# Kernel tuning notes

Hardware: AMD Instinct MI355X
Metric: run time of the kernel (lower is better)

The kernel has to match this reference:

```python
"""Hybrid diffusion / flow-matching backbone: 2 trunk layers over latent tokens with a context prefix.

Layer 0 (even): bidirectional S5 state-space head groups + Conformer convolution head groups,
one combined input projection, outputs concatenated into one output projection.
Layer 1 (odd): multi-scale centred pooling mixer (PoolFormer style, 4 channel groups).
Every layer: squared-ReLU MLP. adaLN-style shift/scale/gate from SiLU(c) (latent) or SiLU(c_ctx) (context).

Inputs:  x (BATCH, SEQ, D_MODEL), c (BATCH, D_MODEL), ctx (BATCH, CTX_LEN, D_MODEL), c_ctx (D_MODEL,), parameters.
Output:  (BATCH, SEQ, D_MODEL) latent stream after the final RMSNorm.
"""
import math
import jax, jax.numpy as jnp
from jax import lax

D_MODEL = 1024
BATCH = 1
SEQ = 16384
DEPTH = 2

GRID_W = 64
CTX_LEN = 256
N_EVEN = (DEPTH + 1) // 2
N_ODD = DEPTH // 2
S5_WIDTH = D_MODEL // 2
S5_H = 16
S5_GROUPS = S5_WIDTH // S5_H
S5_P = 64
CONV_WIDTH = D_MODEL - S5_WIDTH
CONV_K = 31
IN_EVEN = S5_WIDTH + 2 * CONV_WIDTH
POOL_WINDOWS = (2, 4, 8, 16)
POOL_GROUPS = len(POOL_WINDOWS)
POOL_CH = D_MODEL // POOL_GROUPS
D_FF = 4 * D_MODEL
N_MOD = 6
EPS = 1e-6
DT_MIN = 1e-3
DT_MAX = 1e-1
LAMBDA_RE_MAX = -1e-4


def rms_norm(x, g):
    xf = x.astype(jnp.float32)
    y = xf * lax.rsqrt(jnp.mean(xf * xf, axis=-1, keepdims=True) + EPS)
    return (y * g.astype(jnp.float32)).astype(x.dtype)


def layer_norm(x, g, b):
    xf = x.astype(jnp.float32)
    xc = xf - jnp.mean(xf, axis=-1, keepdims=True)
    var = jnp.mean(xc * xc, axis=-1, keepdims=True)
    y = xc * lax.rsqrt(var + EPS) * g.astype(jnp.float32) + b.astype(jnp.float32)
    return y.astype(x.dtype)


def modulate(h, shift, scale):
    return h * (1 + scale[:, None]) + shift[:, None]


def ada_mod(cvec, w, b, dtype):
    m = jax.nn.silu(cvec.astype(jnp.float32)) @ w.astype(jnp.float32) + b.astype(jnp.float32)
    return jnp.split(m.astype(dtype), N_MOD, axis=-1)


def grid_pos_embed(rows, dtype):
    row = jnp.repeat(jnp.arange(rows, dtype=jnp.float32), GRID_W)
    col = jnp.tile(jnp.arange(GRID_W, dtype=jnp.float32), rows)
    quarter = D_MODEL // 4
    omega = 1.0 / (10000.0 ** (jnp.arange(quarter, dtype=jnp.float32) / quarter))
    def emb(pos):
        ang = pos[:, None] * omega[None, :]
        return jnp.concatenate([jnp.sin(ang), jnp.cos(ang)], axis=-1)
    return jnp.concatenate([emb(row), emb(col)], axis=-1).astype(dtype)


def s5_discretize(lam_re, lam_im, log_step, b_re, b_im, c_re, c_im):
    lam = lax.complex(jnp.minimum(lam_re.astype(jnp.float32), LAMBDA_RE_MAX), lam_im.astype(jnp.float32))
    dt = jnp.exp(log_step.astype(jnp.float32))[:, None]
    lam_bar = jnp.exp(lam * dt)
    b = lax.complex(b_re.astype(jnp.float32), b_im.astype(jnp.float32))
    b_bar = ((lam_bar - 1.0) / lam)[..., None] * b
    cm = lax.complex(c_re.astype(jnp.float32), c_im.astype(jnp.float32))
    return lam_bar, b_bar, cm


def _ssm_combine(left, right):
    a_l, b_l = left
    a_r, b_r = right
    return a_r * a_l, a_r * b_l + b_r


def s5_scan(ug, lam_bar, b_bar, cm, s0):
    bu = jnp.einsum('blgh,gph->blgp', ug.astype(jnp.complex64), b_bar)
    bu = bu.at[:, 0].add(lam_bar[None] * s0)
    a = jnp.broadcast_to(lam_bar, bu.shape)
    _, states = lax.associative_scan(_ssm_combine, (a, bu), axis=1)
    y = jnp.einsum('blgp,ghp->blgh', states, cm).real
    return y, states[:, -1]


def even_mixer(h, ep, s0_f, s0_b):
    (w_in, w_out, lam_re, lam_im, log_step, b_re, b_im, c_re, c_im,
     d_skip, w_glu, conv_w, conv_b, ln_g, ln_b) = ep
    bsz, length, _ = h.shape
    z = h @ w_in
    u = z[..., :S5_WIDTH]
    v = z[..., S5_WIDTH:S5_WIDTH + CONV_WIDTH]
    gt = z[..., S5_WIDTH + CONV_WIDTH:]
    uf = u.astype(jnp.float32)
    ug = uf.reshape(bsz, length, S5_GROUPS, S5_H)
    lb_f, bb_f, cm_f = s5_discretize(lam_re[0], lam_im[0], log_step[0], b_re[0], b_im[0], c_re[0], c_im[0])
    lb_b, bb_b, cm_b = s5_discretize(lam_re[1], lam_im[1], log_step[1], b_re[1], b_im[1], c_re[1], c_im[1])
    y_f, s_f = s5_scan(ug, lb_f, bb_f, cm_f, s0_f)
    y_b, s_b = s5_scan(jnp.flip(ug, axis=1), lb_b, bb_b, cm_b, s0_b)
    ya = (y_f + jnp.flip(y_b, axis=1)).reshape(bsz, length, S5_WIDTH) + d_skip.astype(jnp.float32) * uf
    ya = jax.nn.gelu(ya)
    ya = ya * jax.nn.sigmoid(ya @ w_glu.astype(jnp.float32))
    vb = v * jax.nn.sigmoid(gt)
    vb = lax.conv_general_dilated(vb, conv_w.astype(vb.dtype)[:, None, :], window_strides=(1,),
                                  padding=[(CONV_K // 2, CONV_K // 2)],
                                  dimension_numbers=('NWC', 'WIO', 'NWC'),
                                  feature_group_count=CONV_WIDTH) + conv_b
    vb = jax.nn.silu(layer_norm(vb, ln_g, ln_b))
    y = jnp.concatenate([ya.astype(h.dtype), vb], axis=-1) @ w_out
    return y, s_f, s_b


def centred_mean_minus_self(xg, win):
    bsz, length, ch = xg.shape
    left = win // 2
    right = win - 1 - left
    cs = jnp.concatenate([jnp.zeros((bsz, 1, ch), xg.dtype), jnp.cumsum(xg, axis=1)], axis=1)
    t = jnp.arange(length)
    lo = jnp.maximum(t - left, 0)
    hi = jnp.minimum(t + right, length - 1)
    s = jnp.take(cs, hi + 1, axis=1) - jnp.take(cs, lo, axis=1)
    cnt = (hi - lo + 1).astype(jnp.float32)[None, :, None]
    return s / cnt - xg


def pool_mixer(h, pool_w, pool_b, pool_scale):
    hf = h.astype(jnp.float32)
    outs = []
    for gi, win in enumerate(POOL_WINDOWS):
        hg = hf[..., gi * POOL_CH:(gi + 1) * POOL_CH]
        pg = centred_mean_minus_self(hg, win)
        outs.append(pg @ pool_w[gi].astype(jnp.float32) + pool_b[gi].astype(jnp.float32))
    y = jnp.concatenate(outs, axis=-1) * pool_scale.astype(jnp.float32)
    return y.astype(h.dtype)


def sq_relu_mlp(h, w1, w2):
    return jnp.square(jax.nn.relu(h @ w1)) @ w2


def setup_inputs(seed: int = 0) -> dict:
    key = jax.random.key(seed)
    ks = jax.random.split(key, 32)
    f32 = jnp.float32
    def nrm(k, shape, s):
        return jax.random.normal(k, shape, f32) * s
    n_idx = jnp.arange(S5_P, dtype=f32)
    return {
        'x': nrm(ks[0], (BATCH, SEQ, D_MODEL), 1.0),
        'c': nrm(ks[1], (BATCH, D_MODEL), 1.0),
        'ctx': nrm(ks[2], (BATCH, CTX_LEN, D_MODEL), 1.0),
        'c_ctx': nrm(ks[3], (D_MODEL,), 1.0),
        'w_ada': nrm(ks[4], (DEPTH, D_MODEL, N_MOD * D_MODEL), 0.5 * D_MODEL ** -0.5),
        'b_ada': nrm(ks[5], (DEPTH, N_MOD * D_MODEL), 0.02),
        'norm_mix_g': 1.0 + nrm(ks[6], (DEPTH, D_MODEL), 0.02),
        'norm_mlp_g': 1.0 + nrm(ks[7], (DEPTH, D_MODEL), 0.02),
        'w_in': nrm(ks[8], (N_EVEN, D_MODEL, IN_EVEN), D_MODEL ** -0.5),
        'w_out': nrm(ks[9], (N_EVEN, D_MODEL, D_MODEL), D_MODEL ** -0.5),
        's5_lam_re': -0.5 + nrm(ks[10], (N_EVEN, 2, S5_GROUPS, S5_P), 0.01),
        's5_lam_im': math.pi * n_idx + nrm(ks[11], (N_EVEN, 2, S5_GROUPS, S5_P), 0.01),
        's5_log_step': jax.random.uniform(ks[12], (N_EVEN, 2, S5_GROUPS), f32,
                                          minval=math.log(DT_MIN), maxval=math.log(DT_MAX)),
        's5_b_re': nrm(ks[13], (N_EVEN, 2, S5_GROUPS, S5_P, S5_H), (2 * S5_H) ** -0.5),
        's5_b_im': nrm(ks[14], (N_EVEN, 2, S5_GROUPS, S5_P, S5_H), (2 * S5_H) ** -0.5),
        's5_c_re': nrm(ks[15], (N_EVEN, 2, S5_GROUPS, S5_H, S5_P), S5_P ** -0.5),
        's5_c_im': nrm(ks[16], (N_EVEN, 2, S5_GROUPS, S5_H, S5_P), S5_P ** -0.5),
        's5_d': nrm(ks[17], (N_EVEN, S5_WIDTH), 0.5),
        's5_w_glu': nrm(ks[18], (N_EVEN, S5_WIDTH, S5_WIDTH), S5_WIDTH ** -0.5),
        'conv_w': nrm(ks[19], (N_EVEN, CONV_K, CONV_WIDTH), CONV_K ** -0.5),
        'conv_b': nrm(ks[20], (N_EVEN, CONV_WIDTH), 0.02),
        'conv_ln_g': 1.0 + nrm(ks[21], (N_EVEN, CONV_WIDTH), 0.02),
        'conv_ln_b': nrm(ks[22], (N_EVEN, CONV_WIDTH), 0.02),
        'pool_w': nrm(ks[23], (N_ODD, POOL_GROUPS, POOL_CH, POOL_CH), POOL_CH ** -0.5),
        'pool_b': nrm(ks[24], (N_ODD, POOL_GROUPS, POOL_CH), 0.02),
        'pool_scale': 1.0 + nrm(ks[25], (N_ODD, D_MODEL), 0.1),
        'mlp_w1': nrm(ks[26], (DEPTH, D_MODEL, D_FF), D_MODEL ** -0.5),
        'mlp_w2': nrm(ks[27], (DEPTH, D_FF, D_MODEL), D_FF ** -0.5),
        'final_g': 1.0 + nrm(ks[28], (D_MODEL,), 0.02),
    }


def reference(x, c, ctx, c_ctx, w_ada, b_ada, norm_mix_g, norm_mlp_g, w_in, w_out,
              s5_lam_re, s5_lam_im, s5_log_step, s5_b_re, s5_b_im, s5_c_re, s5_c_im,
              s5_d, s5_w_glu, conv_w, conv_b, conv_ln_g, conv_ln_b,
              pool_w, pool_b, pool_scale, mlp_w1, mlp_w2, final_g):
    bsz, length, _ = x.shape
    ROWS = length // GRID_W
    h = x + grid_pos_embed(ROWS, x.dtype)[None]
    hc = ctx
    for i in range(DEPTH):
        j = i // 2
        ctx_next = i < DEPTH - 1
        sh1, sc1, g1, sh2, sc2, g2 = ada_mod(c, w_ada[i], b_ada[i], h.dtype)
        n_x = modulate(rms_norm(h, norm_mix_g[i]), sh1, sc1)
        if i % 2 == 0 or ctx_next:
            csh1, csc1, cg1, csh2, csc2, cg2 = ada_mod(c_ctx[None], w_ada[i], b_ada[i], hc.dtype)
            n_c = modulate(rms_norm(hc, norm_mix_g[i]), csh1, csc1)
        if i % 2 == 0:
            ep = (w_in[j], w_out[j], s5_lam_re[j], s5_lam_im[j], s5_log_step[j],
                  s5_b_re[j], s5_b_im[j], s5_c_re[j], s5_c_im[j], s5_d[j], s5_w_glu[j],
                  conv_w[j], conv_b[j], conv_ln_g[j], conv_ln_b[j])
            zeros = jnp.zeros((hc.shape[0], S5_GROUPS, S5_P), jnp.complex64)
            y_c, s_f, s_b = even_mixer(n_c, ep, zeros, zeros)
            y_x, _, _ = even_mixer(n_x, ep, s_f, s_b)
        else:
            y_x = pool_mixer(n_x, pool_w[j], pool_b[j], pool_scale[j])
            if ctx_next:
                y_c = pool_mixer(n_c, pool_w[j], pool_b[j], pool_scale[j])
        h = h + g1[:, None] * y_x
        h = h + g2[:, None] * sq_relu_mlp(modulate(rms_norm(h, norm_mlp_g[i]), sh2, sc2), mlp_w1[i], mlp_w2[i])
        if ctx_next:
            hc = hc + cg1[:, None] * y_c
            hc = hc + cg2[:, None] * sq_relu_mlp(modulate(rms_norm(hc, norm_mlp_g[i]), csh2, csc2), mlp_w1[i], mlp_w2[i])
    return rms_norm(h, final_g)
```

## Files before the change

### kernel.hip

```cpp
#include <hip/hip_runtime.h>
#include <hip/hip_cooperative_groups.h>
#include <cstdio>
namespace cg = cooperative_groups;

#define LAS __attribute__((address_space(3)))
typedef unsigned short bf16_t;
typedef short bf16x8 __attribute__((ext_vector_type(8)));
typedef float f32x4 __attribute__((ext_vector_type(4)));
typedef float f32x2 __attribute__((ext_vector_type(2)));
typedef unsigned u32x4 __attribute__((ext_vector_type(4)));
typedef unsigned u32x2 __attribute__((ext_vector_type(2)));

constexpr int L = 16384, D = 1024, NCTX = 256, MROWS = L + NCTX, DFF = 4096;
constexpr int TCH = 32;
constexpr int NCH = L / TCH;
constexpr int UGR = 768, UGK = 768;
constexpr int NTHR = 512, NWAVES = 8;
constexpr int LDS_BYTES = 136 * 1024;
constexpr int XCD_BAR_WORDS_C = 3456;
constexpr int LDS_BARST_OFF = LDS_BYTES - 16;

constexpr size_t WS_WIN = 0;
constexpr size_t WS_WOUT = WS_WIN + (size_t)1536 * 1024 * 2;
constexpr size_t WS_WGLU = WS_WOUT + (size_t)1024 * 1024 * 2;
// ... 81 lines not shown
        __builtin_amdgcn_global_load_lds((const unsigned*)((const char*)(gbase) + (voff)[_i]), (LAS unsigned*)(lds + (bufoff) + ldsw + _i * 8192), 16, 0, 0); } while (0)
#define PG8_LDA(dst, b, h) do { _Pragma("unroll") for (int m = 0; m < 4; ++m) _Pragma("unroll") for (int k = 0; k < 2; ++k) dst[m][k] = *(const LAS bf16x8*)(lds + PG8_SA(b, h) + aoff + m * 2048 + k * 1024); } while (0)
#define PG8_LDB(dst, b, h) do { _Pragma("unroll") for (int n = 0; n < 2; ++n) _Pragma("unroll") for (int k = 0; k < 2; ++k) dst[n][k] = *(const LAS bf16x8*)(lds + PG8_SB(b, h) + boff + n * 2048 + k * 1024); } while (0)
#define PG8_MMA(ai, bj, At, Bt) do { __builtin_amdgcn_s_setprio(1); _Pragma("unroll") for (int m = 0; m < 4; ++m) _Pragma("unroll") for (int n = 0; n < 2; ++n) _Pragma("unroll") for (int k = 0; k < 2; ++k) \
        acc[ai][bj][m][n] = __builtin_amdgcn_mfma_f32_16x16x32_bf16(Bt[n][k], At[m][k], acc[ai][bj][m][n], 0, 0, 0); __builtin_amdgcn_s_setprio(0); } while (0)
#define PG8_WAIT_V(n) asm volatile("s_waitcnt vmcnt(" #n ")" ::: "memory")
#define PG8_WAIT_L(n) asm volatile("s_waitcnt lgkmcnt(" #n ")" ::: "memory")
#define PG8_BAR __builtin_amdgcn_s_barrier()
#define PG8_SCHED __builtin_amdgcn_sched_barrier(0)
    Unit cur, nxt; int ui = 0;
    if (!S.next(0, cur)) return;
    f32x4 acc[2][2][4][2];
#pragma unroll
    for (int a = 0; a < 2; ++a)
#pragma unroll
        for (int b = 0; b < 2; ++b)
#pragma unroll
            for (int m = 0; m < 4; ++m)
#pragma unroll
                for (int n = 0; n < 2; ++n) acc[a][b][m][n] = (f32x4){0.f, 0.f, 0.f, 0.f};
    bf16x8 At[4][2], B0[2][2], B1[2][2];
    const char* cA = (const char*)g.A + (size_t)cur.g * g.sA * 2 + (size_t)cur.pm * tstepA; const char* cB = (const char*)g.Bt + (size_t)cur.g * g.sB * 2 + (size_t)cur.pn * tstepB;
    PG8_STAGE(PG8_SB(0, 0), cB, voffB); PG8_STAGE(PG8_SA(0, 0), cA, voffA); PG8_STAGE(PG8_SB(0, 1), cB + hstepB, voffB); PG8_STAGE(PG8_SA(0, 1), cA + hstepA, voffA);
    if (wr == 1) PG8_BAR;
    PG8_WAIT_V(4); PG8_BAR;
    PG8_STAGE(PG8_SB(1, 0), cB + kstep, voffB); PG8_STAGE(PG8_SA(1, 0), cA + kstep, voffA); PG8_STAGE(PG8_SB(1, 1), cB + hstepB + kstep, voffB);
    PG8_WAIT_V(6); PG8_BAR;
    for (;;) {
        const bool has_next = S.next(ui + 1, nxt);
        const char* nA = has_next ? (const char*)g.A + (size_t)nxt.g * g.sA * 2 + (size_t)nxt.pm * tstepA : cA;
        const char* nB = has_next ? (const char*)g.Bt + (size_t)nxt.g * g.sB * 2 + (size_t)nxt.pn * tstepB : cB;
        for (int t = 0; t < nt; t += 2) {
            const bool last = (t == nt - 2);
            const char* a1 = cA + (size_t)(t + 1) * kstep;
            const char* a2 = last ? nA : cA + (size_t)(t + 2) * kstep; const char* b2 = last ? nB : cB + (size_t)(t + 2) * kstep;
            const char* a3 = a2 + kstep; const char* b3 = b2 + kstep;
            PG8_LDB(B0, 0, 0); PG8_SCHED; PG8_LDA(At, 0, 0); PG8_STAGE(PG8_SA(1, 1), a1 + hstepA, voffA);
            PG8_WAIT_L(8); PG8_BAR; PG8_WAIT_L(0); PG8_MMA(0, 0, At, B0); PG8_BAR; PG8_SCHED;
            PG8_LDB(B1, 0, 1); PG8_STAGE(PG8_SB(0, 0), b2, voffB);
            PG8_BAR; PG8_WAIT_L(0); PG8_MMA(0, 1, At, B1); PG8_BAR;
            PG8_LDA(At, 0, 1); PG8_STAGE(PG8_SA(0, 0), a2, voffA);
            PG8_BAR; PG8_WAIT_L(0); PG8_MMA(1, 0, At, B0); PG8_BAR; PG8_SCHED;
            PG8_STAGE(PG8_SB(0, 1), b2 + hstepB, voffB);
            PG8_WAIT_V(6); PG8_BAR; PG8_MMA(1, 1, At, B1); PG8_BAR;
            PG8_LDB(B0, 1, 0); PG8_SCHED; PG8_LDA(At, 1, 0); PG8_STAGE(PG8_SA(0, 1), a2 + hstepA, voffA);
            PG8_WAIT_L(8); PG8_BAR; PG8_WAIT_L(0); PG8_MMA(0, 0, At, B0); PG8_BAR; PG8_SCHED;
            PG8_LDB(B1, 1, 1); PG8_STAGE(PG8_SB(1, 0), b3, voffB);
            PG8_BAR; PG8_WAIT_L(0); PG8_MMA(0, 1, At, B1); PG8_BAR;
            PG8_LDA(At, 1, 1); PG8_STAGE(PG8_SA(1, 0), a3, voffA);
            PG8_BAR; PG8_WAIT_L(0); PG8_MMA(1, 0, At, B0); PG8_BAR; PG8_SCHED;
            PG8_STAGE(PG8_SB(1, 1), b3 + hstepB, voffB);
            PG8_WAIT_V(6); PG8_BAR; PG8_MMA(1, 1, At, B1); PG8_BAR;
        }
        E(acc, cur, wr, wc, fr, fq);
        if (!has_next) break;
#pragma unroll
        for (int a = 0; a < 2; ++a)
#pragma unroll
            for (int b = 0; b < 2; ++b)
#pragma unroll
                for (int m = 0; m < 4; ++m)
#pragma unroll
                    for (int n = 0; n < 2; ++n) acc[a][b][m][n] = (f32x4){0.f, 0.f, 0.f, 0.f};
        cur = nxt; cA = nA; cB = nB; ++ui;
    }
    PG8_WAIT_V(0);
    if (wr == 0) PG8_BAR;
    PG8_BAR;
#undef PG8_SA
#undef PG8_SB
#undef PG8_STAGE
#undef PG8_LDA
#undef PG8_LDB
#undef PG8_MMA
#undef PG8_WAIT_V
#undef PG8_WAIT_L
#undef PG8_BAR
#undef PG8_SCHED
}

#define EPI_ROWS_BEGIN  _Pragma("unroll") for (int ai = 0; ai < 2; ++ai) _Pragma("unroll") for (int m = 0; m < 4; ++m) { const int row = row0 + ai * HALF + m * 16;
#define EPI_ROWS_END asm volatile("" ::: "memory"); }
#define EPI_ROWS_END2 if (m & 1) asm volatile("" ::: "memory"); }
typedef const f32x4 (&AccRef)[2][2][4][2];

struct EpiWin {
    static constexpr bool PERM = true; bf16_t* UG; bf16_t* ZVG;
    __device__ __forceinline__ void operator()(AccRef acc, const Unit& u, int wr, int wc, int fr, int fq) const {
        const int row0 = u.pm * BM + wr * 64 + fr, colb = u.pn * BM + wc * 32 + 8 * fq;
        EPI_ROWS_BEGIN
#pragma unroll
            for (int bj = 0; bj < 2; ++bj) { const int col = colb + bj * HALF; const f32x4 v0 = acc[ai][bj][m][0], v1 = acc[ai][bj][m][1];
                u32x4 w; w.x = cvt_pk_bf16(v0[0], v0[1]); w.y = cvt_pk_bf16(v0[2], v0[3]); w.z = cvt_pk_bf16(v1[0], v1[1]); w.w = cvt_pk_bf16(v1[2], v1[3]);
                if (col < 512) { const int chunk = row >> 5, tau = row & 31, gg = col >> 4, h0 = col & 15;
                    *(u32x4*)(UG + ((size_t)(gg * UGR + chunk) * UGK + tau * 16 + h0)) = w; }
                else if (row < L) { *(u32x4*)(ZVG + (size_t)row * 1024 + (col - 512)) = w; } }
        EPI_ROWS_END
    }
};
struct EpiF32Store {
    static constexpr bool PERM = false; float* C; int ldc; size_t sC;
    __device__ __forceinline__ void operator()(AccRef acc, const Unit& u, int wr, int wc, int fr, int fq) const {
        const int row0 = u.pm * BM + wr * 64 + fr, col0 = u.pn * BM + wc * 32 + 4 * fq; float* Cb = C + (size_t)u.g * sC;
        EPI_ROWS_BEGIN
#pragma unroll
            for (int bj = 0; bj < 2; ++bj)
#pragma unroll
                for (int n = 0; n < 2; ++n) *(f32x4*)(Cb + (size_t)row * ldc + col0 + bj * HALF + n * 16) = acc[ai][bj][m][n];
        EPI_ROWS_END
    }
};
struct EpiY {
    static constexpr bool PERM = true; bf16_t* YA;
    __device__ __forceinline__ void operator()(AccRef acc, const Unit& u, int wr, int wc, int fr, int fq) const {
        const int row0 = u.pm * BM + wr * 64 + fr, colb = u.pn * BM + wc * 32 + 8 * fq;
        EPI_ROWS_BEGIN
#pragma unroll
            for (int bj = 0; bj < 2; ++bj) { const int col = colb + bj * HALF; const f32x4 v0 = acc[ai][bj][m][0], v1 = acc[ai][bj][m][1];
                u32x4 w; w.x = cvt_pk_bf16(gelu_tanh(v0[0]), gelu_tanh(v0[1])); w.y = cvt_pk_bf16(gelu_tanh(v0[2]), gelu_tanh(v0[3]));
                w.z = cvt_pk_bf16(gelu_tanh(v1[0]), gelu_tanh(v1[1])); w.w = cvt_pk_bf16(gelu_tanh(v1[2]), gelu_tanh(v1[3]));
                const int tau = col >> 4, h0 = col & 15; const size_t t = (size_t)row * TCH + tau;
                *(u32x4*)(YA + t * 512 + u.g * 16 + h0) = w; }
        EPI_ROWS_END
    }
};
struct EpiGlu {
    static constexpr bool PERM = true; const bf16_t* YA; bf16_t* A1;
    __device__ __forceinline__ void operator()(AccRef acc, const Unit& u, int wr, int wc, int fr, int fq) const {
        const int row0 = u.pm * BM + wr * 64 + fr, colb = u.pn * BM + wc * 32 + 8 * fq;
        EPI_ROWS_BEGIN
#pragma unroll
            for (int bj = 0; bj < 2; ++bj) { const int col = colb + bj * HALF; const f32x4 v0 = acc[ai][bj][m][0], v1 = acc[ai][bj][m][1];
                const u32x4 y = *(const u32x4*)(YA + (size_t)row * 512 + col);
                u32x4 w; w.x = cvt_pk_bf16(bf_lo(y.x) * sigmoidf_(v0[0]), bf_hi(y.x) * sigmoidf_(v0[1])); w.y = cvt_pk_bf16(bf_lo(y.y) * sigmoidf_(v0[2]), bf_hi(y.y) * sigmoidf_(v0[3]));
                w.z = cvt_pk_bf16(bf_lo(y.z) * sigmoidf_(v1[0]), bf_hi(y.z) * sigmoidf_(v1[1])); w.w = cvt_pk_bf16(bf_lo(y.w) * sigmoidf_(v1[2]), bf_hi(y.w) * sigmoidf_(v1[3]));
                *(u32x4*)(A1 + (size_t)row * 1024 + col) = w; }
        EPI_ROWS_END
    }
};
struct EpiWout {
    static constexpr bool PERM = true; const float* x; const float* PR; const float* PC; const float* g1; float* H; bf16_t* HB; float* SSP;
    __device__ __forceinline__ void operator()(AccRef acc, const Unit& u, int wr, int wc, int fr, int fq) const {
        const int row0 = u.pm * BM + wr * 64 + fr, colb = u.pn * BM + wc * 32 + 8 * fq;
        f32x4 gq[2][2];
#pragma unroll
        for (int bj = 0; bj < 2; ++bj) { gq[bj][0] = *(const f32x4*)(g1 + colb + bj * HALF); gq[bj][1] = *(const f32x4*)(g1 + colb + bj * HALF + 4); }
        EPI_ROWS_BEGIN float ssq = 0.f;
#pragma unroll
            for (int bj = 0; bj < 2; ++bj) { const int col = colb + bj * HALF;
                const float* xp = x + (size_t)row * D + col; const float* pp = col < 512 ? PR + (size_t)(row >> 6) * 512 + col : PC + (size_t)(row & 63) * 512 + (col - 512);
                const f32x4 h0 = *(const f32x4*)xp + *(const f32x4*)pp + gq[bj][0] * acc[ai][bj][m][0];
                const f32x4 h1 = *(const f32x4*)(xp + 4) + *(const f32x4*)(pp + 4) + gq[bj][1] * acc[ai][bj][m][1];
                float* hp = H + (size_t)row * D + col; *(f32x4*)hp = h0; *(f32x4*)(hp + 4) = h1;
                u32x4 hb; hb.x = cvt_pk_bf16(h0[0], h0[1]); hb.y = cvt_pk_bf16(h0[2], h0[3]); hb.z = cvt_pk_bf16(h1[0], h1[1]); hb.w = cvt_pk_bf16(h1[2], h1[3]);
                *(u32x4*)(HB + (size_t)row * D + col) = hb;
                ssq += ((h0[0] * h0[0] + h0[1] * h0[1]) + (h0[2] * h0[2] + h0[3] * h0[3])) + ((h1[0] * h1[0] + h1[1] * h1[1]) + (h1[2] * h1[2] + h1[3] * h1[3])); }
            ssq += __shfl_xor(ssq, 16); ssq += __shfl_xor(ssq, 32);
            if (fq == 0) SSP[(size_t)row * 16 + u.pn * 4 + wc] = ssq;
        EPI_ROWS_END2
    }
};
struct EpiMlp1 {
    static constexpr bool PERM = true; bf16_t* HD; const float* SS; const float* B1;
    __device__ __forceinline__ void operator()(AccRef acc, const Unit& u, int wr, int wc, int fr, int fq) const {
        const int row0 = u.pm * BM + wr * 64 + fr, colb = u.pn * BM + wc * 32 + 8 * fq;
        f32x4 cb[2][2]; float rs[8];
#pragma unroll
        for (int bj = 0; bj < 2; ++bj) { cb[bj][0] = *(const f32x4*)(B1 + colb + bj * HALF); cb[bj][1] = *(const f32x4*)(B1 + colb + bj * HALF + 4); }
#pragma unroll
        for (int q = 0; q < 8; ++q) { const int row = row0 + (q >> 2) * HALF + (q & 3) * 16; const f32x4* sp = (const f32x4*)(SS + (size_t)row * 16);
            const f32x4 sq = (sp[0] + sp[1]) + (sp[2] + sp[3]); rs[q] = rsqrtf(((sq[0] + sq[1]) + (sq[2] + sq[3])) * (1.0f / D) + 1e-6f); }
        EPI_ROWS_BEGIN const float rsr = rs[ai * 4 + m];
#pragma unroll
            for (int bj = 0; bj < 2; ++bj) { const int col = colb + bj * HALF;
                f32x4 v0 = acc[ai][bj][m][0] * rsr + cb[bj][0], v1 = acc[ai][bj][m][1] * rsr + cb[bj][1];
#pragma unroll
                for (int j = 0; j < 4; ++j) { const float a = fmaxf(v0[j], 0.f), b = fmaxf(v1[j], 0.f); v0[j] = a * a; v1[j] = b * b; }
                u32x4 w; w.x = cvt_pk_bf16(v0[0], v0[1]); w.y = cvt_pk_bf16(v0[2], v0[3]); w.z = cvt_pk_bf16(v1[0], v1[1]); w.w = cvt_pk_bf16(v1[2], v1[3]);
                *(u32x4*)(HD + (size_t)row * DFF + col) = w; }
        EPI_ROWS_END
    }
};
struct EpiMlp2 {
    static constexpr bool PERM = true; const float* g2; float* H;
    __device__ __forceinline__ void operator()(AccRef acc, const Unit& u, int wr, int wc, int fr, int fq) const {
        const int row0 = u.pm * BM + wr * 64 + fr, colb = u.pn * BM + wc * 32 + 8 * fq;
        f32x4 gq[2][2];
#pragma unroll
        for (int bj = 0; bj < 2; ++bj) { gq[bj][0] = *(const f32x4*)(g2 + colb + bj * HALF); gq[bj][1] = *(const f32x4*)(g2 + colb + bj * HALF + 4); }
        EPI_ROWS_BEGIN
#pragma unroll
            for (int bj = 0; bj < 2; ++bj) { const int col = colb + bj * HALF; float* hp = H + (size_t)row * D + col;
                *(f32x4*)hp = *(const f32x4*)hp + gq[bj][0] * acc[ai][bj][m][0];
                *(f32x4*)(hp + 4) = *(const f32x4*)(hp + 4) + gq[bj][1] * acc[ai][bj][m][1]; }
        EPI_ROWS_END2
    }
};
struct EpiPool {
    static constexpr bool PERM = true; const float* g1; const float* pb; const float* ps; float* H; bf16_t* HB; float* SSP;
    __device__ __forceinline__ void operator()(AccRef acc, const Unit& u, int wr, int wc, int fr, int fq) const {
        const int row0 = u.pm * BM + wr * 64 + fr, colb = u.g * 256 + wc * 32 + 8 * fq;
        f32x4 gs[2][2], gb[2][2];
#pragma unroll
        for (int bj = 0; bj < 2; ++bj)
#pragma unroll
            for (int q = 0; q < 2; ++q) { const int c = colb + bj * HALF + 4 * q; const f32x4 g = *(const f32x4*)(g1 + c), sc = *(const f32x4*)(ps + c); gs[bj][q] = g * sc; gb[bj][q] = gs[bj][q] * *(const f32x4*)(pb + c); }
        EPI_ROWS_BEGIN float ssq = 0.f;
#pragma unroll
            for (int bj = 0; bj < 2; ++bj) { const int col = colb + bj * HALF; float* hp = H + (size_t)row * D + col;
                const f32x4 h0 = *(const f32x4*)hp + (gs[bj][0] * acc[ai][bj][m][0] + gb[bj][0]);
                const f32x4 h1 = *(const f32x4*)(hp + 4) + (gs[bj][1] * acc[ai][bj][m][1] + gb[bj][1]);
                *(f32x4*)hp = h0; *(f32x4*)(hp + 4) = h1;
                u32x4 hb; hb.x = cvt_pk_bf16(h0[0], h0[1]); hb.y = cvt_pk_bf16(h0[2], h0[3]); hb.z = cvt_pk_bf16(h1[0], h1[1]); hb.w = cvt_pk_bf16(h1[2], h1[3]);
                *(u32x4*)(HB + (size_t)row * D + col) = hb;
                ssq += ((h0[0] * h0[0] + h0[1] * h0[1]) + (h0[2] * h0[2] + h0[3] * h0[3])) + ((h1[0] * h1[0] + h1[1] * h1[1]) + (h1[2] * h1[2] + h1[3] * h1[3])); }
            ssq += __shfl_xor(ssq, 16); ssq += __shfl_xor(ssq, 32);
            if (fq == 0) SSP[(size_t)row * 16 + u.g * 4 + wc] = ssq;
        EPI_ROWS_END2
    }
};

#define XB_TMO      128
#define XB_XCNT(j)  (256  + 64 * (j))
#define XB_XSUB(j)  (1280 + 64 * (j))
#define XB_XGEN(j)  (2304 + 64 * (j))
#define XB_TOP      3328
#define XB_TOPGEN   3392
#define XCD_BAR_WORDS 3456
#define XB_SPIN_CAP (1u << 22)
__device__ __forceinline__ unsigned xb_ld(unsigned* p)              { return __hip_atomic_load(p, __ATOMIC_RELAXED, __HIP_MEMORY_SCOPE_AGENT); }
__device__ __forceinline__ unsigned xb_add(unsigned* p, unsigned v) { return __hip_atomic_fetch_add(p, v, __ATOMIC_RELAXED, __HIP_MEMORY_SCOPE_AGENT); }
__device__ __forceinline__ unsigned xb_xcc_id() { return (unsigned)__builtin_amdgcn_s_getreg((3 << 11) | 20) & 0xFu; }
#define XB_SPIN(cond, bar) do { unsigned _sp = 0; while (cond) { __builtin_amdgcn_s_sleep(1); \
    if ((++_sp & 255u) == 0u) { if (xb_ld(&(bar)[XB_TMO])) break; if (_sp > XB_SPIN_CAP) { atomicAdd(&(bar)[XB_TMO], 1u); break; } } } } while (0)
struct XcdBarrier { unsigned* bar; unsigned x; volatile LAS unsigned* st; };
__device__ __forceinline__ XcdBarrier xcd_barrier_post(unsigned* bar, volatile LAS unsigned* st) {
    XcdBarrier b; b.bar = bar; b.x = (unsigned)__builtin_amdgcn_readfirstlane((int)xb_xcc_id()); b.st = st;
    if (threadIdx.x == 0) (void)xb_add(&bar[XB_XCNT(b.x)], 1u);
    return b;
}
__device__ __forceinline__ void xcd_barrier_complete(unsigned* bar, unsigned x, unsigned& nloc, unsigned& nx) {
    const unsigned G = gridDim.x * gridDim.y * gridDim.z;
    unsigned sum, cnt, mine, sp = 0u;
    for (;;) {
        sum = 0u; cnt = 0u; mine = 0u;
#pragma unroll
        for (unsigned j = 0; j < 16; ++j) { const unsigned c = xb_ld(&bar[XB_XCNT(j)]); sum += c; cnt += (c > 0u) ? 1u : 0u; mine = (j == x) ? c : mine; }
        if (sum == G) break;
        __builtin_amdgcn_s_sleep(1);
        if ((++sp & 255u) == 0u) { if (xb_ld(&bar[XB_TMO])) break; if (sp > XB_SPIN_CAP) { atomicAdd(&bar[XB_TMO], 1u); break; } }
    }
    nloc = mine > 0u ? mine : 1u; nx = cnt > 0u ? cnt : 1u;
}
__device__ __forceinline__ void xcd_barrier(const XcdBarrier& b) {
    asm volatile("s_waitcnt vmcnt(0)" ::: "memory");
    __syncthreads();
    if (threadIdx.x == 0) {
        unsigned* bar = b.bar; unsigned bx = b.x; asm volatile("" : "+s"(bar), "+s"(bx));
        __builtin_amdgcn_s_waitcnt(0);
        unsigned nloc = b.st[0], nx = b.st[1];
        if (nloc == 0u) { xcd_barrier_complete(bar, bx, nloc, nx); b.st[0] = nloc; b.st[1] = nx; }
        const unsigned old = xb_add(&bar[XB_XSUB(bx)], 1u);
        const unsigned gen = old / nloc;
        if (old + 1u == (gen + 1u) * nloc) {
            __builtin_amdgcn_fence(__ATOMIC_RELEASE, "agent");
            asm volatile("s_waitcnt vmcnt(0)" ::: "memory");
            const unsigned og = xb_add(&bar[XB_TOP], 1u);
            const unsigned tg = og / nx;
            if (og + 1u == (tg + 1u) * nx) xb_add(&bar[XB_TOPGEN], 1u);
            else XB_SPIN(xb_ld(&bar[XB_TOPGEN]) == tg, bar);
            __builtin_amdgcn_fence(__ATOMIC_ACQUIRE, "agent");
            xb_add(&bar[XB_XGEN(bx)], 1u);
            asm volatile("s_waitcnt vmcnt(0)" ::: "memory");
        } else {
            XB_SPIN(xb_ld(&bar[XB_XGEN(bx)]) == gen, bar);
            __builtin_amdgcn_fence(__ATOMIC_ACQUIRE, "agent");
            asm volatile("s_waitcnt vmcnt(0)" ::: "memory");
        }
    }
    __syncthreads();
}

struct Params {
    const float *x, *c, *ctx, *c_ctx, *w_ada, *b_ada, *norm_mix_g, *norm_mlp_g, *w_in, *w_out;
    const float *lam_re, *lam_im, *log_step, *b_re, *b_im, *c_re, *c_im, *s5_d, *w_glu, *conv_w, *conv_b, *ln_g, *ln_b;
    const float *pool_w, *pool_b, *pool_scale, *mlp_w1, *mlp_w2, *final_g;
    float* out; unsigned char* ws;
    int cg_sync, pad;
};

typedef const Params __attribute__((address_space(4))) CParams;

__device__ __forceinline__ void transpose_item(const float* W, int K, int N, bf16_t* WT, LAS float* scr, int item, int lane, const float* gsg = nullptr, const float* gss = nullptr, const float* shv = nullptr, float* bias = nullptr) {
    const int nblk = N / 32, kb = item / nblk, nb = item % nblk, k0 = 64 * kb, n0 = 32 * nb;
    float tv[32];
// ... 294 lines not shown
#pragma unroll
        for (int q = 0; q < 6; ++q) { const float nr = pr * pr - pi * pi, ni = 2.0f * pr * pi; pr = nr; pi = ni; }
        const float* sl = SLOC + (size_t)g * UGR * 256 + dir * 128 + lane;
        bf16_t* ug = UG + (size_t)g * UGR * UGK + 512 + dir * 128 + lane;
        const long sstp = dir == 0 ? 256 : -256, ustp = dir == 0 ? UGK : -UGK; const int ch0 = dir == 0 ? wave * 64 : NCH - 1 - wave * 64;
        float sr = 0.f, si = 0.f;
        if (wave == 0) {
            float cr[8], ci[8];
#pragma unroll
            for (int q = 0; q < 8; ++q) { const int ch = dir == 0 ? NCH + q : NCH + 7 - q; cr[q] = sl[(size_t)ch * 256]; ci[q] = sl[(size_t)ch * 256 + 64]; }
#pragma unroll
            for (int q = 0; q < 8; ++q) { const float nr = lam.x * sr - lam.y * si + cr[q], ni = lam.x * si + lam.y * sr + ci[q]; sr = nr; si = ni; } }
        float ir = sr, ii = si;
        { const float* sp = sl + (size_t)ch0 * 256;
#pragma unroll 1
          for (int jb = 0; jb < 4; ++jb) { float br[16], bi[16];
#pragma unroll
              for (int j = 0; j < 16; ++j) { br[j] = sp[(long)j * sstp]; bi[j] = sp[(long)j * sstp + 64]; }
#pragma unroll
              for (int j = 0; j < 16; ++j) { const float nr = lam.x * sr - lam.y * si + br[j], ni = lam.x * si + lam.y * sr + bi[j]; sr = nr; si = ni; }
              sp += 16 * sstp; } }
        EX[wave * 64 + lane] = (f32x2){sr, si};
        __syncthreads();
        if (wave > 0) { f32x2 f = EX[lane];
            for (int j = 1; j < wave; ++j) { const f32x2 e = EX[j * 64 + lane]; const float nr = pr * f.x - pi * f.y + e.x, ni = pr * f.y + pi * f.x + e.y; f.x = nr; f.y = ni; }
            ir = f.x; ii = f.y; }
        sr = ir; si = ii;
        { const float* sp = sl + (size_t)ch0 * 256; bf16_t* up = ug + (size_t)ch0 * UGK;
#pragma unroll 1
          for (int jb = 0; jb < 4; ++jb) { float br[16], bi[16];
#pragma unroll
              for (int j = 0; j < 16; ++j) { br[j] = sp[(long)j * sstp]; bi[j] = sp[(long)j * sstp + 64]; }
#pragma unroll
              for (int j = 0; j < 16; ++j) { const unsigned w = cvt_pk_bf16(sr, si);
                  up[(long)j * ustp] = (bf16_t)(w & 0xffffu); up[(long)j * ustp + 64] = (bf16_t)(w >> 16);
                  const float nr = lam.x * sr - lam.y * si + br[j], ni = lam.x * si + lam.y * sr + bi[j]; sr = nr; si = ni; }
              sp += 16 * sstp; up += 16 * ustp; } }
        __syncthreads();
    }
    }
#endif
    GRID_BAR();

#if PH(5)
    for (int rep_ = 0; rep_ < REP(5); ++rep_) { if (rep_) GRID_BAR(); PHASE_IDS
    { GemmD g{}; g.A = UG; g.Bt = MMAT; g.lda = UGK; g.ldb = 768; g.K = 768; g.sA = (size_t)UGR * UGK; g.sB = (size_t)512 * 768;
      S.nM = 2; S.nN = 2; S.nB = 32; EpiY E; E.YA = YA; gemm_phase(lds, g, S, E); }
    if (bid >= 128 && G > 128) mlp_transposes(p, lds, 4096, 2048, (bid - 128) * NWAVES + wave, (G - 128) * NWAVES, wave, lane);
    else if (G <= 128) { __syncthreads(); mlp_transposes(p, lds, 4096, 2048, gw, NGW, wave, lane); }
    }
#endif
    GRID_BAR();

#if PH(6)
    for (int rep_ = 0; rep_ < REP(6); ++rep_) { if (rep_) GRID_BAR(); PHASE_IDS
    { GemmD g{}; g.A = YA; g.Bt = WT_glu; g.lda = 512; g.ldb = 512; g.K = 512; g.sA = 0; g.sB = 0;
      S.nM = L / 256; S.nN = 2; S.nB = 1; EpiGlu E; E.YA = YA; E.A1 = BUFA; gemm_phase(lds, g, S, E); }
    if (bid >= 128 && G > 128) mlp_transposes(p, lds, 6144, 2048, (bid - 128) * NWAVES + wave, (G - 128) * NWAVES, wave, lane);
    else if (G <= 128) { __syncthreads(); mlp_transposes(p, lds, 6144, 2048, gw, NGW, wave, lane); }
    }
#endif
    GRID_BAR();

#if PH(7)
    for (int rep_ = 0; rep_ < REP(7); ++rep_) { if (rep_) GRID_BAR(); PHASE_IDS
    { GemmD g{}; g.A = BUFA; g.Bt = WT_out; g.lda = 1024; g.ldb = 1024; g.K = 1024; g.sA = 0; g.sB = 0;
      S.nM = L / 256; S.nN = 4; S.nB = 1; EpiWout E; E.x = p.x; E.PR = PR; E.PC = PC; E.g1 = MOD + 2 * 1024; E.H = H; E.HB = HB; E.SSP = SSQ; gemm_phase(lds, g, S, E); }
    }
#endif
    GRID_BAR();

#define mod (MOD + (layer == 0 ? 0 : 2 * 6144))
    { constexpr int layer = 0;
#if PH(11)
    for (int rep_ = 0; rep_ < REP(11); ++rep_) { if (rep_) GRID_BAR(); PHASE_IDS
        { GemmD g{}; g.A = HB; g.Bt = WT_1 + (size_t)layer * 4096 * 1024; g.lda = 1024; g.ldb = 1024; g.K = 1024; g.sA = 0; g.sB = 0;
          S.nM = L / 256; S.nN = 16; S.nB = 1; EpiMlp1 E; E.HD = HD; E.SS = SSQ + (size_t)layer * L * 16; E.B1 = B1V + layer * DFF; gemm_phase(lds, g, S, E); }
    }
#endif
        GRID_BAR();
#if PH(12)
    for (int rep_ = 0; rep_ < REP(12); ++rep_) { if (rep_) GRID_BAR(); PHASE_IDS
        { GemmD g{}; g.A = HD; g.Bt = WT_2 + (size_t)layer * 1024 * 4096; g.lda = 4096; g.ldb = 4096; g.K = 4096; g.sA = 0; g.sB = 0;
          S.nM = L / 256; S.nN = 4; S.nB = 1; EpiMlp2 E; E.g2 = mod + 5 * 1024; E.H = H; gemm_phase(lds, g, S, E); }
    }
#endif
        GRID_BAR();
    }
    { constexpr int layer = 1;
#if PH(8)
    for (int rep_ = 0; rep_ < REP(8); ++rep_) { if (rep_) GRID_BAR(); PHASE_IDS
            LAS bf16_t* ns = (LAS bf16_t*)lds;
            for (int it = bid; it < L / 32; it += G) { const int t0 = it * 32;
                for (int rb = wave; rb < 47; rb += 3 * NWAVES) { f32x4 v[3][4];
#pragma unroll
                    for (int q = 0; q < 3; ++q) { const int r = rb + q * NWAVES; int t = t0 - 8 + r; t = t < 0 ? 0 : (t > L - 1 ? L - 1 : t);
                        if (r < 47) { const f32x4* hr = (const f32x4*)(H + (size_t)t * D) + lane;
#pragma unroll
                            for (int j = 0; j < 4; ++j) v[q][j] = hr[64 * j]; } }
#pragma unroll
                    for (int q = 0; q < 3; ++q) { const int r = rb + q * NWAVES; const int t = t0 - 8 + r;
                        if (r < 47) {
                            if (t >= 0 && t < L) { float s = 0.f;
#pragma unroll
                                for (int j = 0; j < 4; ++j) s += (v[q][j].x * v[q][j].x + v[q][j].y * v[q][j].y) + (v[q][j].z * v[q][j].z + v[q][j].w * v[q][j].w);
                                const float rstd = rsqrtf(wave_sum(s) * (1.0f / D) + 1e-6f);
#pragma unroll
                                for (int j = 0; j < 4; ++j) { const int c = 4 * lane + 256 * j;
                                    const f32x4 gv = *(const f32x4*)(p.norm_mix_g + D + c), sh = *(const f32x4*)(mod + c), sc = *(const f32x4*)(mod + 1024 + c);
                                    const f32x4 y = (v[q][j] * rstd * gv) * (1.0f + sc) + sh;
                                    u32x2 w; w.x = cvt_pk_bf16(y.x, y.y); w.y = cvt_pk_bf16(y.z, y.w); *(LAS u32x2*)(ns + r * 1024 + c) = w; }
                            } else {
#pragma unroll
                                for (int j = 0; j < 4; ++j) *(LAS u32x2*)(ns + r * 1024 + 4 * lane + 256 * j) = (u32x2){0u, 0u}; } } } }
                __syncthreads();
                { const int gi = tid >> 7, win = 2 << gi, left = win >> 1, right = win - 1 - left;
                  float s0 = 0.f, s1 = 0.f;
                  for (int r = 8 - left; r <= 8 + right; ++r) { const unsigned w = *(const LAS unsigned*)(ns + r * 1024 + 2 * tid); s0 += bf_lo(w); s1 += bf_hi(w); }
                  for (int to = 0; to < 32; ++to) { const int t = t0 + to;
                      if (to > 0) { const unsigned wn = *(const LAS unsigned*)(ns + (to + 8 + right) * 1024 + 2 * tid), wo = *(const LAS unsigned*)(ns + (to + 7 - left) * 1024 + 2 * tid);
                          s0 += bf_lo(wn) - bf_lo(wo); s1 += bf_hi(wn) - bf_hi(wo); }
                      const unsigned ws_ = *(const LAS unsigned*)(ns + (to + 8) * 1024 + 2 * tid);
                      const int lo = max(t - left, 0), hi = min(t + right, L - 1); const float inv = 1.0f / (float)(hi - lo + 1);
                      *(unsigned*)(BUFA + (size_t)t * 1024 + 2 * tid) = cvt_pk_bf16(s0 * inv - bf_lo(ws_), s1 * inv - bf_hi(ws_)); } }
                __syncthreads();
            }
    }
#endif
            GRID_BAR();
#if PH(9)
    for (int rep_ = 0; rep_ < REP(9); ++rep_) { if (rep_) GRID_BAR(); PHASE_IDS
            { GemmD g{}; g.A = BUFA; g.Bt = WT_pool; g.lda = 1024; g.ldb = 256; g.K = 256; g.sA = 256; g.sB = (size_t)256 * 256;
              S.nM = L / 256; S.nN = 1; S.nB = 4; EpiPool E; E.g1 = mod + 2 * 1024; E.pb = p.pool_b; E.ps = p.pool_scale; E.H = H; E.HB = HB; E.SSP = SSQ + (size_t)L * 16; gemm_phase(lds, g, S, E); }
    }
#endif
            GRID_BAR();
#if PH(11)
    for (int rep_ = 0; rep_ < REP(11); ++rep_) { if (rep_) GRID_BAR(); PHASE_IDS
        { GemmD g{}; g.A = HB; g.Bt = WT_1 + (size_t)layer * 4096 * 1024; g.lda = 1024; g.ldb = 1024; g.K = 1024; g.sA = 0; g.sB = 0;
          S.nM = L / 256; S.nN = 16; S.nB = 1; EpiMlp1 E; E.HD = HD; E.SS = SSQ + (size_t)layer * L * 16; E.B1 = B1V + layer * DFF; gemm_phase(lds, g, S, E); }
    }
#endif
        GRID_BAR();
#if PH(12)
    for (int rep_ = 0; rep_ < REP(12); ++rep_) { if (rep_) GRID_BAR(); PHASE_IDS
        { GemmD g{}; g.A = HD; g.Bt = WT_2 + (size_t)layer * 1024 * 4096; g.lda = 4096; g.ldb = 4096; g.K = 4096; g.sA = 0; g.sB = 0;
          S.nM = L / 256; S.nN = 4; S.nB = 1; EpiMlp2 E; E.g2 = mod + 5 * 1024; E.H = H; gemm_phase(lds, g, S, E); }
    }
#endif
        GRID_BAR();
    }

    for (int es_ = 0; es_ < EXTRA_SYNCS; ++es_) GRID_BAR();
    { PHASE_IDS
    for (int rowb = gw; rowb < L; rowb += 4 * NGW) { f32x4 v[4][4];
#pragma unroll
        for (int r = 0; r < 4; ++r) { const int row = rowb + r * NGW; if (row < L) { const f32x4* hr = (const f32x4*)(H + (size_t)row * D) + lane;
#pragma unroll
            for (int j = 0; j < 4; ++j) v[r][j] = hr[64 * j]; } }
#pragma unroll
        for (int r = 0; r < 4; ++r) { const int row = rowb + r * NGW; if (row < L) { f32x4* hr = (f32x4*)(H + (size_t)row * D) + lane; float s = 0.f;
#pragma unroll
            for (int j = 0; j < 4; ++j) s += (v[r][j].x * v[r][j].x + v[r][j].y * v[r][j].y) + (v[r][j].z * v[r][j].z + v[r][j].w * v[r][j].w);
            const float rstd = rsqrtf(wave_sum(s) * (1.0f / D) + 1e-6f);
#pragma unroll
            for (int j = 0; j < 4; ++j) { const f32x4 gv = *((const f32x4*)p.final_g + lane + 64 * j); hr[64 * j] = v[r][j] * rstd * gv; } } } }
    }
}

extern "C" void kernel_launch(void* const* d_in, const int* in_sizes, int n_in, void* d_out, int out_size, void* d_ws, size_t ws_size, hipStream_t stream) {
    static int grid_blocks = 0;
    if (grid_blocks == 0) {
        int dev = 0, cus = 0, per_cu = 0;
        if (hipGetDevice(&dev) != hipSuccess || hipDeviceGetAttribute(&cus, hipDeviceAttributeMultiprocessorCount, dev) != hipSuccess) { fprintf(stderr, "kernel_launch: device query failed\n"); grid_blocks = -1; return; }
        if (hipFuncSetAttribute((const void*)fwd_megakernel, hipFuncAttributeMaxDynamicSharedMemorySize, LDS_BYTES) != hipSuccess) { fprintf(stderr, "kernel_launch: hipFuncSetAttribute failed\n"); grid_blocks = -1; return; }
        if (hipOccupancyMaxActiveBlocksPerMultiprocessor(&per_cu, (const void*)fwd_megakernel, NTHR, LDS_BYTES) != hipSuccess || per_cu < 1) { fprintf(stderr, "kernel_launch: occupancy query says %d blocks per CU\n", per_cu); (void)hipGetLastError(); }
        if (ws_size < WS_END || n_in != 29 || out_size != L * D) { fprintf(stderr, "kernel_launch: unexpected sizes (ws %zu need %zu, n_in %d, out %d)\n", ws_size, (size_t)WS_END, n_in, out_size); grid_blocks = -1; return; }
        grid_blocks = cus;
    }
    if (grid_blocks < 0) return;
    Params p{};
    const float** f = (const float**)&p;
    for (int i = 0; i < 29; ++i) f[i] = (const float*)d_in[i];
    p.out = (float*)d_out; p.ws = (unsigned char*)d_ws; p.cg_sync = 0; p.pad = 0;
    if (hipMemsetAsync((unsigned char*)d_ws + WS_SS, 0, WS_ACC_BYTES, stream) != hipSuccess) { fprintf(stderr, "kernel_launch: hipMemsetAsync of the accumulators failed\n"); return; }
    if (hipMemsetAsync((unsigned char*)d_ws + WS_BAR, 0, (size_t)XCD_BAR_WORDS_C * 4, stream) != hipSuccess) { fprintf(stderr, "kernel_launch: hipMemsetAsync of the barrier words failed\n"); return; }
    void* args[] = {&p};
    hipError_t e = hipLaunchCooperativeKernel((const void*)fwd_megakernel, dim3(grid_blocks), dim3(NTHR), args, LDS_BYTES, stream);
    if (e != hipSuccess) fprintf(stderr, "cooperative launch failed: %s (grid %d)\n", hipGetErrorString(e), grid_blocks);
}
```

Measured before the change: 1.024 ms.

## Carry residual stream in bf16 between phases instead of fp32

The fp32 residual buffer H is dropped as the inter-phase carrier. Epilogues now read and write only the bf16 copy HB, and the pool-mixer prologue loads bf16 rows. Only the final MLP2 epilogue writes fp32 output into H. This halves residual read/write traffic across several GEMM epilogues and the pooling stage, but it introduces bf16 rounding of the residual at each layer, which may affect accuracy.

```diff
diff --git a/kernel.hip b/kernel.hip
--- a/kernel.hip
+++ b/kernel.hip
@@ -187,6 +187,7 @@
 #define EPI_ROWS_BEGIN  _Pragma("unroll") for (int ai = 0; ai < 2; ++ai) _Pragma("unroll") for (int m = 0; m < 4; ++m) { const int row = row0 + ai * HALF + m * 16;
 #define EPI_ROWS_END asm volatile("" ::: "memory"); }
 #define EPI_ROWS_END2 if (m & 1) asm volatile("" ::: "memory"); }
+#define EPI_ROWS_END4 if (m == 3) asm volatile("" ::: "memory"); }
 typedef const f32x4 (&AccRef)[2][2][4][2];
 
 struct EpiWin {
@@ -256,7 +257,6 @@
                 const float* xp = x + (size_t)row * D + col; const float* pp = col < 512 ? PR + (size_t)(row >> 6) * 512 + col : PC + (size_t)(row & 63) * 512 + (col - 512);
                 const f32x4 h0 = *(const f32x4*)xp + *(const f32x4*)pp + gq[bj][0] * acc[ai][bj][m][0];
                 const f32x4 h1 = *(const f32x4*)(xp + 4) + *(const f32x4*)(pp + 4) + gq[bj][1] * acc[ai][bj][m][1];
-                float* hp = H + (size_t)row * D + col; *(f32x4*)hp = h0; *(f32x4*)(hp + 4) = h1;
                 u32x4 hb; hb.x = cvt_pk_bf16(h0[0], h0[1]); hb.y = cvt_pk_bf16(h0[2], h0[3]); hb.z = cvt_pk_bf16(h1[0], h1[1]); hb.w = cvt_pk_bf16(h1[2], h1[3]);
                 *(u32x4*)(HB + (size_t)row * D + col) = hb;
                 ssq += ((h0[0] * h0[0] + h0[1] * h0[1]) + (h0[2] * h0[2] + h0[3] * h0[3])) + ((h1[0] * h1[0] + h1[1] * h1[1]) + (h1[2] * h1[2] + h1[3] * h1[3])); }
@@ -286,8 +286,8 @@
         EPI_ROWS_END
     }
 };
-struct EpiMlp2 {
-    static constexpr bool PERM = true; const float* g2; float* H;
+template <bool FINAL> struct EpiMlp2 {
+    static constexpr bool PERM = true; const float* g2; bf16_t* HB; float* OUT;
     __device__ __forceinline__ void operator()(AccRef acc, const Unit& u, int wr, int wc, int fr, int fq) const {
         const int row0 = u.pm * BM + wr * 64 + fr, colb = u.pn * BM + wc * 32 + 8 * fq;
         f32x4 gq[2][2];
@@ -295,10 +295,12 @@
         for (int bj = 0; bj < 2; ++bj) { gq[bj][0] = *(const f32x4*)(g2 + colb + bj * HALF); gq[bj][1] = *(const f32x4*)(g2 + colb + bj * HALF + 4); }
         EPI_ROWS_BEGIN
 #pragma unroll
-            for (int bj = 0; bj < 2; ++bj) { const int col = colb + bj * HALF; float* hp = H + (size_t)row * D + col;
-                *(f32x4*)hp = *(const f32x4*)hp + gq[bj][0] * acc[ai][bj][m][0];
-                *(f32x4*)(hp + 4) = *(const f32x4*)(hp + 4) + gq[bj][1] * acc[ai][bj][m][1]; }
-        EPI_ROWS_END2
+            for (int bj = 0; bj < 2; ++bj) { const int col = colb + bj * HALF; bf16_t* hbp = HB + (size_t)row * D + col; const u32x4 r = *(const u32x4*)hbp;
+                const f32x4 h0 = (f32x4){bf_lo(r.x), bf_hi(r.x), bf_lo(r.y), bf_hi(r.y)} + gq[bj][0] * acc[ai][bj][m][0];
+                const f32x4 h1 = (f32x4){bf_lo(r.z), bf_hi(r.z), bf_lo(r.w), bf_hi(r.w)} + gq[bj][1] * acc[ai][bj][m][1];
+                if (FINAL) { float* op = OUT + (size_t)row * D + col; *(f32x4*)op = h0; *(f32x4*)(op + 4) = h1; }
+                else { u32x4 hb; hb.x = cvt_pk_bf16(h0[0], h0[1]); hb.y = cvt_pk_bf16(h0[2], h0[3]); hb.z = cvt_pk_bf16(h1[0], h1[1]); hb.w = cvt_pk_bf16(h1[2], h1[3]); *(u32x4*)hbp = hb; } }
+        EPI_ROWS_END4
     }
 };
 struct EpiPool {
@@ -312,10 +314,9 @@
             for (int q = 0; q < 2; ++q) { const int c = colb + bj * HALF + 4 * q; const f32x4 g = *(const f32x4*)(g1 + c), sc = *(const f32x4*)(ps + c); gs[bj][q] = g * sc; gb[bj][q] = gs[bj][q] * *(const f32x4*)(pb + c); }
         EPI_ROWS_BEGIN float ssq = 0.f;
 #pragma unroll
-            for (int bj = 0; bj < 2; ++bj) { const int col = colb + bj * HALF; float* hp = H + (size_t)row * D + col;
-                const f32x4 h0 = *(const f32x4*)hp + (gs[bj][0] * acc[ai][bj][m][0] + gb[bj][0]);
-                const f32x4 h1 = *(const f32x4*)(hp + 4) + (gs[bj][1] * acc[ai][bj][m][1] + gb[bj][1]);
-                *(f32x4*)hp = h0; *(f32x4*)(hp + 4) = h1;
+            for (int bj = 0; bj < 2; ++bj) { const int col = colb + bj * HALF; const u32x4 r = *(const u32x4*)(HB + (size_t)row * D + col);
+                const f32x4 h0 = (f32x4){bf_lo(r.x), bf_hi(r.x), bf_lo(r.y), bf_hi(r.y)} + (gs[bj][0] * acc[ai][bj][m][0] + gb[bj][0]);
+                const f32x4 h1 = (f32x4){bf_lo(r.z), bf_hi(r.z), bf_lo(r.w), bf_hi(r.w)} + (gs[bj][1] * acc[ai][bj][m][1] + gb[bj][1]);
                 u32x4 hb; hb.x = cvt_pk_bf16(h0[0], h0[1]); hb.y = cvt_pk_bf16(h0[2], h0[3]); hb.z = cvt_pk_bf16(h1[0], h1[1]); hb.w = cvt_pk_bf16(h1[2], h1[3]);
                 *(u32x4*)(HB + (size_t)row * D + col) = hb;
                 ssq += ((h0[0] * h0[0] + h0[1] * h0[1]) + (h0[2] * h0[2] + h0[3] * h0[3])) + ((h1[0] * h1[0] + h1[1] * h1[1]) + (h1[2] * h1[2] + h1[3] * h1[3])); }
@@ -776,7 +777,7 @@
 #if PH(12)
     for (int rep_ = 0; rep_ < REP(12); ++rep_) { if (rep_) GRID_BAR(); PHASE_IDS
         { GemmD g{}; g.A = HD; g.Bt = WT_2 + (size_t)layer * 1024 * 4096; g.lda = 4096; g.ldb = 4096; g.K = 4096; g.sA = 0; g.sB = 0;
-          S.nM = L / 256; S.nN = 4; S.nB = 1; EpiMlp2 E; E.g2 = mod + 5 * 1024; E.H = H; gemm_phase(lds, g, S, E); }
+          S.nM = L / 256; S.nN = 4; S.nB = 1; EpiMlp2<false> E; E.g2 = mod + 5 * 1024; E.HB = HB; E.OUT = H; gemm_phase(lds, g, S, E); }
     }
 #endif
         GRID_BAR();
@@ -786,27 +787,31 @@
     for (int rep_ = 0; rep_ < REP(8); ++rep_) { if (rep_) GRID_BAR(); PHASE_IDS
             LAS bf16_t* ns = (LAS bf16_t*)lds;
             for (int it = bid; it < L / 32; it += G) { const int t0 = it * 32;
-                for (int rb = wave; rb < 47; rb += 3 * NWAVES) { f32x4 v[3][4];
+                for (int rb = wave; rb < 47; rb += 3 * NWAVES) { u32x4 v[3][2];
 #pragma unroll
                     for (int q = 0; q < 3; ++q) { const int r = rb + q * NWAVES; int t = t0 - 8 + r; t = t < 0 ? 0 : (t > L - 1 ? L - 1 : t);
-                        if (r < 47) { const f32x4* hr = (const f32x4*)(H + (size_t)t * D) + lane;
-#pragma unroll
-                            for (int j = 0; j < 4; ++j) v[q][j] = hr[64 * j]; } }
+                        if (r < 47) { const u32x4* hr = (const u32x4*)(HB + (size_t)t * D) + lane; v[q][0] = hr[0]; v[q][1] = hr[64]; } }
 #pragma unroll
                     for (int q = 0; q < 3; ++q) { const int r = rb + q * NWAVES; const int t = t0 - 8 + r;
                         if (r < 47) {
-                            if (t >= 0 && t < L) { float s = 0.f;
-#pragma unroll
-                                for (int j = 0; j < 4; ++j) s += (v[q][j].x * v[q][j].x + v[q][j].y * v[q][j].y) + (v[q][j].z * v[q][j].z + v[q][j].w * v[q][j].w);
+                            if (t >= 0 && t < L) { float f[2][8]; float s = 0.f;
+#pragma unroll
+                                for (int j = 0; j < 2; ++j) { f[j][0] = bf_lo(v[q][j].x); f[j][1] = bf_hi(v[q][j].x); f[j][2] = bf_lo(v[q][j].y); f[j][3] = bf_hi(v[q][j].y);
+                                    f[j][4] = bf_lo(v[q][j].z); f[j][5] = bf_hi(v[q][j].z); f[j][6] = bf_lo(v[q][j].w); f[j][7] = bf_hi(v[q][j].w);
+#pragma unroll
+                                    for (int e = 0; e < 8; ++e) s += f[j][e] * f[j][e]; }
                                 const float rstd = rsqrtf(wave_sum(s) * (1.0f / D) + 1e-6f);
 #pragma unroll
-                                for (int j = 0; j < 4; ++j) { const int c = 4 * lane + 256 * j;
-                                    const f32x4 gv = *(const f32x4*)(p.norm_mix_g + D + c), sh = *(const f32x4*)(mod + c), sc = *(const f32x4*)(mod + 1024 + c);
-                                    const f32x4 y = (v[q][j] * rstd * gv) * (1.0f + sc) + sh;
-                                    u32x2 w; w.x = cvt_pk_bf16(y.x, y.y); w.y = cvt_pk_bf16(y.z, y.w); *(LAS u32x2*)(ns + r * 1024 + c) = w; }
+                                for (int j = 0; j < 2; ++j) { const int c = 8 * lane + 512 * j; float y[8];
+#pragma unroll
+                                    for (int hq = 0; hq < 2; ++hq) { const f32x4 gv = *(const f32x4*)(p.norm_mix_g + D + c + 4 * hq), sh = *(const f32x4*)(mod + c + 4 * hq), sc = *(const f32x4*)(mod + 1024 + c + 4 * hq);
+#pragma unroll
+                                        for (int e = 0; e < 4; ++e) y[4 * hq + e] = (f[j][4 * hq + e] * rstd * gv[e]) * (1.0f + sc[e]) + sh[e]; }
+                                    u32x4 w; w.x = cvt_pk_bf16(y[0], y[1]); w.y = cvt_pk_bf16(y[2], y[3]); w.z = cvt_pk_bf16(y[4], y[5]); w.w = cvt_pk_bf16(y[6], y[7]);
+                                    *(LAS u32x4*)(ns + r * 1024 + c) = w; }
                             } else {
 #pragma unroll
-                                for (int j = 0; j < 4; ++j) *(LAS u32x2*)(ns + r * 1024 + 4 * lane + 256 * j) = (u32x2){0u, 0u}; } } } }
+                                for (int j = 0; j < 2; ++j) *(LAS u32x4*)(ns + r * 1024 + 8 * lane + 512 * j) = (u32x4){0u, 0u, 0u, 0u}; } } } }
                 __syncthreads();
                 { const int gi = tid >> 7, win = 2 << gi, left = win >> 1, right = win - 1 - left;
                   float s0 = 0.f, s1 = 0.f;
@@ -839,7 +844,7 @@
 #if PH(12)
     for (int rep_ = 0; rep_ < REP(12); ++rep_) { if (rep_) GRID_BAR(); PHASE_IDS
         { GemmD g{}; g.A = HD; g.Bt = WT_2 + (size_t)layer * 1024 * 4096; g.lda = 4096; g.ldb = 4096; g.K = 4096; g.sA = 0; g.sB = 0;
-          S.nM = L / 256; S.nN = 4; S.nB = 1; EpiMlp2 E; E.g2 = mod + 5 * 1024; E.H = H; gemm_phase(lds, g, S, E); }
+          S.nM = L / 256; S.nN = 4; S.nB = 1; EpiMlp2<true> E; E.g2 = mod + 5 * 1024; E.HB = HB; E.OUT = H; gemm_phase(lds, g, S, E); }
     }
 #endif
         GRID_BAR();
```

Result: faster. 965.3 us (-5.7%).
